# Optimization experiments

Hardware: AMD Instinct MI355X
Metric: run time of the kernel (lower is better)

Reference implementation:

```python
import jax, jax.numpy as jnp
from jax import lax

D_MODEL = 1024
BATCH = 8
SEQ = 2048
DEPTH = 2
DEC_BATCH = 128
DEC_SEQ = 8
PAST_LEN = 2048

N_MIXERS = 2
N_A = (DEPTH + 1) // 2
N_B = DEPTH // 2
RW_HEAD = 64
RW_HEADS = D_MODEL // RW_HEAD
RW_DECAY_LORA = 64
RW_AAA_LORA = 64
RW_GATE_LORA = 160
RW_GN_EPS = 64e-5
ATT_GROUPS = ((128, 1), (512, 4), (2048, 16))
N_GROUPS = 3
ATT_HEADS = 8
ATT_HEAD_DIM = 64
ATT_WIDTH = ATT_HEADS * ATT_HEAD_DIM
ATT_SCALE = ATT_HEAD_DIM ** -0.5
ROT_DIM = ATT_HEAD_DIM // 4
ROPE_THETA = 500000.0
D_FF = 2816
CONV_W = 3
NORM_EPS = 1e-6
F32 = jnp.float32


def rmsnorm(x, g):
    xf = x.astype(F32)
    y = xf * lax.rsqrt(jnp.mean(xf * xf, axis=-1, keepdims=True) + NORM_EPS)
    return (y * g.astype(F32)).astype(x.dtype)


def rope(x, pos):
    half = ROT_DIM // 2
    inv = jnp.power(ROPE_THETA, -jnp.arange(half, dtype=F32) / half)
    ang = pos.astype(F32)[:, None] * inv[None, :]
    cos = jnp.cos(ang)[None, :, None, :]
    sin = jnp.sin(ang)[None, :, None, :]
    xf = x.astype(F32)
    x1, x2 = xf[..., :half], xf[..., half:ROT_DIM]
    out = jnp.concatenate([x1 * cos - x2 * sin, x2 * cos + x1 * sin, xf[..., ROT_DIM:]], axis=-1)
    return out.astype(x.dtype)


def rwkv7_mix(xn, shift_prev, s0, p):
    (mu, wr, wk, wv, wo, w0, w1, w2, a0, a1, a2, g1, g2, k_k, k_a, r_k, lnx_g, lnx_b) = p
    b, t, d = xn.shape
    h, n = RW_HEADS, RW_HEAD
    prev = jnp.concatenate([shift_prev[:, None, :].astype(xn.dtype), xn[:, :-1]], axis=1)
    xx = prev - xn
    xr, xw, xk, xv, xa, xg = [xn + xx * mu[i] for i in range(6)]
    r = xr @ wr
    k = xk @ wk
    v = xv @ wv
    w = -jax.nn.softplus(-(w0 + jnp.tanh(xw @ w1) @ w2)) - 0.5
    a = jax.nn.sigmoid(a0 + (xa @ a1) @ a2)
    g = jax.nn.sigmoid(xg @ g1) @ g2
    heads = lambda z: z.reshape(b, t, h, n).astype(F32)
    kk = heads(k * k_k)
    kk = kk / jnp.maximum(jnp.linalg.norm(kk, axis=-1, keepdims=True), 1e-12)
    k = k * (1 + (a - 1) * k_a)
    r_h, k_h, v_h, a_h = heads(r), heads(k), heads(v), heads(a)
    decay = jnp.exp(-jnp.exp(heads(w)))

    def step(S, inp):
        r_t, d_t, k_t, v_t, kk_t, a_t = inp
        sk = jnp.einsum('bhvk,bhk->bhv', S, kk_t)
        S = (S * d_t[:, :, None, :] - sk[..., None] * (kk_t * a_t)[:, :, None, :]
             + v_t[..., None] * k_t[:, :, None, :])
        return S, jnp.einsum('bhvk,bhk->bhv', S, r_t)

    tm = lambda z: jnp.swapaxes(z, 0, 1)
    s_fin, ys = lax.scan(step, s0.astype(F32),
                         (tm(r_h), tm(decay), tm(k_h), tm(v_h), tm(kk), tm(a_h)))
    y = tm(ys)
    mean = jnp.mean(y, axis=-1, keepdims=True)
    var = jnp.mean(jnp.square(y - mean), axis=-1, keepdims=True)
    y = ((y - mean) * lax.rsqrt(var + RW_GN_EPS)).reshape(b, t, d) * lnx_g + lnx_b
    bonus = jnp.sum(r_h * k_h * r_k, axis=-1, keepdims=True) * v_h
    y = (y + bonus.reshape(b, t, d)).astype(xn.dtype)
    out = (y * g) @ wo
    return out, xn[:, -1], s_fin.astype(s0.dtype)


def dilated_group_prompt(q, k, v, window, dil):
    b, s, h, e = q.shape
    blk = window // dil
    n_sub = s // dil
    nb = -(-n_sub // blk)
    lp = nb * blk

    def sub(z):
        z = z.reshape(b, n_sub, dil, h, e).transpose(0, 2, 1, 3, 4)
        return jnp.pad(z, ((0, 0), (0, 0), (0, lp - n_sub), (0, 0), (0, 0)))

    def band(z):
        z = jnp.pad(sub(z), ((0, 0), (0, 0), (blk, 0), (0, 0), (0, 0))).reshape(b, dil, nb + 1, blk, h, e)
        return jnp.concatenate([z[:, :, :-1], z[:, :, 1:]], axis=3)

    qb = sub(q).reshape(b, dil, nb, blk, h, e)
    kb, vb = band(k), band(v)
    sc = jnp.einsum('bdnqhe,bdnkhe->bdnqhk', qb, kb, preferred_element_type=F32) * ATT_SCALE
    qi = jnp.arange(blk)[:, None]
    kj = jnp.arange(2 * blk)[None, :]
    dist = qi + blk - kj
    kidx = jnp.arange(nb)[:, None, None] * blk + kj[None] - blk
    valid = (dist >= 0)[None] & (dist <= blk)[None] & (kidx >= 0)
    sc = jnp.where(valid[None, None, :, :, None, :], sc, -jnp.inf)
    lse = jax.nn.logsumexp(sc, axis=-1)
    pr = jnp.exp(sc - lse[..., None])
    o = jnp.einsum('bdnqhk,bdnkhe->bdnqhe', pr, vb.astype(F32))
    o = o.reshape(b, dil, lp, h, e)[:, :, :n_sub].transpose(0, 2, 1, 3, 4).reshape(b, s, h, e)
    lse = lse.reshape(b, dil, lp, h)[:, :, :n_sub].transpose(0, 2, 1, 3).reshape(b, s, h)
    return o, lse


def dilated_group_sample(q, k_all, v_all, window, dil, offset):
    t = q.shape[1]
    nk = window // dil + 1
    idx = offset + jnp.arange(t)[:, None] - dil * jnp.arange(nk)[None, :]
    valid = idx >= 0
    idx = jnp.maximum(idx, 0)
    kg = jnp.take(k_all, idx, axis=1)
    vg = jnp.take(v_all, idx, axis=1)
    sc = jnp.einsum('bthe,btjhe->bthj', q, kg, preferred_element_type=F32) * ATT_SCALE
    sc = jnp.where(valid[None, :, None, :], sc, -jnp.inf)
    lse = jax.nn.logsumexp(sc, axis=-1)
    pr = jnp.exp(sc - lse[..., None])
    o = jnp.einsum('bthj,btjhe->bthe', pr, vg.astype(F32))
    return o, lse


def dilated_attention(xn, pos, bufs, wqkv, wo):
    b, t, _ = xn.shape
    qkv = (xn @ wqkv).reshape(b, t, 3, N_GROUPS, ATT_HEADS, ATT_HEAD_DIM)
    outs, lses, new = [], [], []
    for gi in range(N_GROUPS):
        window, dil = ATT_GROUPS[gi]
        q = rope(qkv[:, :, 0, gi], pos)
        k = rope(qkv[:, :, 1, gi], pos)
        v = qkv[:, :, 2, gi]
        if bufs is None:
            o, lse = dilated_group_prompt(q, k, v, window, dil)
            keep = min(window, t)
            new.append(jnp.stack([k[:, t - keep:], v[:, t - keep:]], axis=2))
        else:
            buf = bufs[gi].astype(k.dtype)
            k_all = jnp.concatenate([buf[:, :, 0], k], axis=1)
            v_all = jnp.concatenate([buf[:, :, 1], v], axis=1)
            o, lse = dilated_group_sample(q, k_all, v_all, window, dil, buf.shape[1])
            new.append(jnp.stack([k, v], axis=2))
        outs.append(o)
        lses.append(lse)
    wts = jax.nn.softmax(jnp.stack(lses), axis=0)
    o = jnp.sum(wts[..., None] * jnp.stack(outs), axis=0)
    y = o.reshape(b, t, ATT_WIDTH).astype(xn.dtype) @ wo
    return y, new


def conv_ffn(xn, prev, wup, cw, cb, wdown):
    t = xn.shape[1]
    hid = xn @ wup
    hp = jnp.concatenate([prev.astype(hid.dtype), hid], axis=1)
    c = cb
    for j in range(CONV_W):
        c = c + hp[:, j:j + t] * cw[j]
    gate, val = jnp.split(c, 2, axis=-1)
    out = (jax.nn.gelu(gate, approximate=True) * val) @ wdown
    return out, hp[:, t:]


def run_trunk(x, pos, shift0, wkv0, kv_bufs, conv0, norm_g, rw, at_wqkv, at_wo, ff):
    new_shift, new_wkv, new_conv = [], [], []
    new_kv = [[], [], []]
    ia = 0
    ib = 0
    for layer in range(DEPTH):
        g = norm_g[layer]
        hn = rmsnorm(x, g[0])
        if layer % N_MIXERS == 0:
            mo, sh, st = rwkv7_mix(hn, shift0[ia], wkv0[ia], [p[ia] for p in rw])
            new_shift.append(sh)
            new_wkv.append(st)
            ia += 1
        else:
            bufs = None if kv_bufs is None else [buf[ib] for buf in kv_bufs]
            mo, kvs = dilated_attention(hn, pos, bufs, at_wqkv[ib], at_wo[ib])
            for gi in range(N_GROUPS):
                new_kv[gi].append(kvs[gi])
            ib += 1
        x = x + rmsnorm(mo, g[1])
        hn = rmsnorm(x, g[2])
        fo, cs = conv_ffn(hn, conv0[layer], ff[0][layer], ff[1][layer], ff[2][layer], ff[3][layer])
        new_conv.append(cs)
        x = x + rmsnorm(fo, g[3])
    kv_out = [jnp.stack(kv) for kv in new_kv]
    return x, jnp.stack(new_shift), jnp.stack(new_wkv), kv_out, jnp.stack(new_conv)


def setup_inputs(seed: int = 0) -> dict:
    key = jax.random.key(seed)
    ks = iter(jax.random.split(key, 64))
    nrm = lambda shape, scale=1.0: jax.random.normal(next(ks), shape, F32) * scale
    D = D_MODEL
    H, N = RW_HEADS, RW_HEAD
    F2 = 2 * D_FF
    wl = [min(w, PAST_LEN) for (w, _) in ATT_GROUPS]
    kvshape = lambda L: (N_B, DEC_BATCH, L, 2, ATT_HEADS, ATT_HEAD_DIM)
    return {
        'x_prompt': nrm((BATCH, SEQ, D)),
        'x_sample': nrm((DEC_BATCH, DEC_SEQ, D)),
        'state_shift': nrm((N_A, DEC_BATCH, D)),
        'state_wkv': nrm((N_A, DEC_BATCH, H, N, N), 0.3),
        'cache_kv_w128': nrm(kvshape(wl[0])),
        'cache_kv_w512': nrm(kvshape(wl[1])),
        'cache_kv_w2048': nrm(kvshape(wl[2])),
        'state_conv': nrm((DEPTH, DEC_BATCH, CONV_W - 1, F2)),
        'norm_g': 1.0 + nrm((DEPTH, 4, D), 0.05),
        'rw_mu': jax.random.uniform(next(ks), (N_A, 6, D), F32),
        'rw_wr': nrm((N_A, D, D), D ** -0.5),
        'rw_wk': nrm((N_A, D, D), D ** -0.5),
        'rw_wv': nrm((N_A, D, D), D ** -0.5),
        'rw_wo': nrm((N_A, D, D), D ** -0.5),
        'rw_w0': nrm((N_A, D), 0.5),
        'rw_w1': nrm((N_A, D, RW_DECAY_LORA), D ** -0.5),
        'rw_w2': nrm((N_A, RW_DECAY_LORA, D), 0.3 * RW_DECAY_LORA ** -0.5),
        'rw_a0': nrm((N_A, D), 0.5),
        'rw_a1': nrm((N_A, D, RW_AAA_LORA), D ** -0.5),
        'rw_a2': nrm((N_A, RW_AAA_LORA, D), 0.3 * RW_AAA_LORA ** -0.5),
        'rw_g1': nrm((N_A, D, RW_GATE_LORA), D ** -0.5),
        'rw_g2': nrm((N_A, RW_GATE_LORA, D), RW_GATE_LORA ** -0.5),
        'rw_kk': 0.85 + nrm((N_A, D), 0.05),
        'rw_ka': 1.0 + nrm((N_A, D), 0.05),
        'rw_rk': nrm((N_A, H, N), 0.1),
        'rw_lnx_g': 1.0 + nrm((N_A, D), 0.05),
        'rw_lnx_b': nrm((N_A, D), 0.02),
        'at_wqkv': nrm((N_B, D, 3 * N_GROUPS * ATT_WIDTH), D ** -0.5),
        'at_wo': nrm((N_B, ATT_WIDTH, D), ATT_WIDTH ** -0.5),
        'ff_wup': nrm((DEPTH, D, F2), D ** -0.5),
        'ff_conv_w': nrm((DEPTH, CONV_W, F2), CONV_W ** -0.5),
        'ff_conv_b': nrm((DEPTH, F2), 0.02),
        'ff_wdown': nrm((DEPTH, D_FF, D), D_FF ** -0.5),
    }


def reference(x_prompt, x_sample, state_shift, state_wkv, cache_kv_w128, cache_kv_w512,
              cache_kv_w2048, state_conv, norm_g, rw_mu, rw_wr, rw_wk, rw_wv, rw_wo,
              rw_w0, rw_w1, rw_w2, rw_a0, rw_a1, rw_a2, rw_g1, rw_g2, rw_kk, rw_ka, rw_rk,
              rw_lnx_g, rw_lnx_b, at_wqkv, at_wo, ff_wup, ff_conv_w, ff_conv_b, ff_wdown):
    rw = (rw_mu, rw_wr, rw_wk, rw_wv, rw_wo, rw_w0, rw_w1, rw_w2, rw_a0, rw_a1, rw_a2,
          rw_g1, rw_g2, rw_kk, rw_ka, rw_rk, rw_lnx_g, rw_lnx_b)
    ff = (ff_wup, ff_conv_w, ff_conv_b, ff_wdown)
    dt = x_prompt.dtype
    bp, tp = x_prompt.shape[0], x_prompt.shape[1]
    ts = x_sample.shape[1]
    pos_p = jnp.arange(tp, dtype=jnp.int32)
    y_prompt, p_shift, p_wkv, p_kv, p_conv = run_trunk(
        x_prompt, pos_p,
        jnp.zeros((N_A, bp, D_MODEL), dt),
        jnp.zeros((N_A, bp, RW_HEADS, RW_HEAD, RW_HEAD), dt),
        None,
# ... rest of the reference not shown
```

## Files before the change

kernel.hip:

```cpp
#include <hip/hip_runtime.h>
#include <cstdio>
#include <cstdint>
namespace pg8 {
#define PG8_LAS __attribute__((address_space(3)))
typedef unsigned short bf16_t;
typedef short bf16x8 __attribute__((ext_vector_type(8)));
typedef float f32x4 __attribute__((ext_vector_type(4)));
typedef float f32x2 __attribute__((ext_vector_type(2)));
typedef unsigned u32x4 __attribute__((ext_vector_type(4)));
typedef unsigned u32x2 __attribute__((ext_vector_type(2)));
constexpr int BM = 256, BK = 64, HALF = 128, HTB = HALF * BK * 2  , STAGE_BYTES = 8 * HTB, NXCD = 8, WGM = 8;

__host__ __device__ __forceinline__ int lds_byte(int r, int c) { const int st = (r >> 4) * 2 + (c >> 5), rr = r & 15, cc = c & 31, ob = rr * 64 + cc * 2; return st * 1024 + (ob ^ (((ob >> 9) & 1) << 5)); }
__host__ __device__ __forceinline__ void stage_rc(int b, int& R, int& C) { const int st = b / 1024, sb = b % 1024, swz = sb ^ (((sb >> 9) & 1) << 5); R = (st >> 1) * 16 + swz / 64; C = (st & 1) * 32 + (swz % 64) / 2; }
__host__ __device__ __forceinline__ int perm32(int rho) { const int n = rho >> 4, i = rho & 15; return 8 * (i >> 2) + 4 * n + (i & 3); }

struct Unit { int pm, pn; };
struct Gemm { const bf16_t* A; const bf16_t* Bt; int M, N, K; size_t a_sel_bytes; };

struct StaticOrder {
    int nM, nN, nwg, G, c;
    __host__ __device__ __forceinline__ void init(int M, int N, int G_, int c_) { nM = M / BM; nN = N / BM; nwg = nM * nN; G = G_; c = c_; }
    __host__ __device__ __forceinline__ bool next(int i, Unit& u) const {
        const long L = (long)i * G + c; if (L >= nwg) return false;
// ... 467 lines not shown
#pragma unroll
    for (int j = 0; j < 4; ++j) { const int n = (lane >> 3) + 8 * j; const LAS float* s = scr + (8 * c) * 33 + n;
        v4u o; o.x = pk2(s[0 * 33], s[1 * 33]); o.y = pk2(s[2 * 33], s[3 * 33]); o.z = pk2(s[4 * 33], s[5 * 33]); o.w = pk2(s[6 * 33], s[7 * 33]);
        *(GAS v4u*)(WT + (size_t)(drow0 + n) * ldt + dcol0 + 8 * c) = o; }
    LDS_WAIT(); asm volatile("" ::: "memory");
}
template <bool GLU = false> __device__ __forceinline__ void transpose_mat(const Ctx& C, const float* W, int K, int N, bf16* WT, int ldt, int row_off, int& base, LAS float* scr) {
    const int nblk = N / 32, nit = ((K + 63) / 64) * nblk;
    int start = (C.gw - base) % C.NGW; if (start < 0) start += C.NGW;
    for (int it = start; it < nit; it += C.NGW) { const int kb = it / nblk, nb = it % nblk, n0 = 32 * nb;
        const int drow = GLU ? (n0 < FF ? (n0 / 128) * 256 + (n0 % 128) : ((n0 - FF) / 128) * 256 + 128 + ((n0 - FF) % 128)) : n0;
        transpose_item(W, N, K, WT, ldt, row_off + drow, 64 * kb, 64 * kb, n0, scr, C.lane); }
    base += nit;
}
__device__ __forceinline__ void zero_rows(const Ctx& C, bf16* WT, int ldt, int r0, int r1) {
    const size_t n16 = (size_t)(r1 - r0) * ldt / 8; GAS v4u* p = (GAS v4u*)(WT + (size_t)r0 * ldt);
    for (size_t i = (size_t)C.bid * 512 + C.tid; i < n16; i += (size_t)C.G * 512) p[i] = (v4u){0u, 0u, 0u, 0u};
}

struct In { const float* p[33]; };

__device__ __forceinline__ void p0_prologue(const Ctx& C, const In& in, unsigned char* ws, float* out) {
    LAS float* scr = (LAS float*)(C.lds + RING_OFF + C.wave * 16384);
    bf16* W1CAT = (bf16*)(ws + WS_W1CAT); bf16* WL2 = (bf16*)(ws + WS_WL2);
    int base = 0;
    transpose_mat(C, in.p[10], D, D, W1CAT, D, 0, base, scr);
    transpose_mat(C, in.p[11], D, D, W1CAT, D, 1024, base, scr);
    transpose_mat(C, in.p[12], D, D, W1CAT, D, 2048, base, scr);
    transpose_mat(C, in.p[15], D, 64, W1CAT, D, 3072, base, scr);
    transpose_mat(C, in.p[18], D, 64, W1CAT, D, 3328, base, scr);
    transpose_mat(C, in.p[20], D, 160, W1CAT, D, 3584, base, scr);
    transpose_mat(C, in.p[13], D, D, (bf16*)(ws + WS_WORW), D, 0, base, scr);
    transpose_mat<true>(C, in.p[29], D, F2, (bf16*)(ws + WS_WUP0), D, 0, base, scr);
    transpose_mat<true>(C, in.p[29] + (size_t)D * F2, D, F2, (bf16*)(ws + WS_WUP1), D, 0, base, scr);
    transpose_mat(C, in.p[32], FF, D, (bf16*)(ws + WS_WDN0), FF, 0, base, scr);
    transpose_mat(C, in.p[32] + (size_t)FF * D, FF, D, (bf16*)(ws + WS_WDN1), FF, 0, base, scr);
    transpose_mat(C, in.p[27], D, NQKV, (bf16*)(ws + WS_WQKV), D, 0, base, scr);
    transpose_mat(C, in.p[28], AW, D, (bf16*)(ws + WS_WOAT), AW, 0, base, scr);
    zero_rows(C, W1CAT, D, 3072 + 64, 3328); zero_rows(C, W1CAT, D, 3328 + 64, 3584); zero_rows(C, W1CAT, D, 3584 + 160, 3840);
    { const float* w2 = in.p[16]; const float* a2 = in.p[19]; const float* g2 = in.p[21];
      for (int idx = C.bid * 512 + C.tid; idx < 48 * 3072; idx += C.G * 512) { const int kc = idx / 3072, n = idx % 3072, k0 = 8 * kc; float v[8];
#pragma unroll
          for (int j = 0; j < 8; ++j) { const int k = k0 + j; float x = 0.f;
              if (n < 1024) { if (k < 64) x = w2[(size_t)k * D + n]; }
              else if (n < 2048) { if (k >= 64 && k < 128) x = a2[(size_t)(k - 64) * D + (n - 1024)]; }
              else { if (k >= 128 && k < 288) x = g2[(size_t)(k - 128) * D + (n - 2048)]; }
              v[j] = x; }
          v4u o; o.x = pk2(v[0], v[1]); o.y = pk2(v[2], v[3]); o.z = pk2(v[4], v[5]); o.w = pk2(v[6], v[7]);
          *(GAS v4u*)(WL2 + (size_t)n * 384 + k0) = o; } }
    { float* rope = (float*)(ws + WS_ROPE);
      for (int idx = C.bid * 512 + C.tid; idx < 2056 * 8; idx += C.G * 512) { const int pos = idx >> 3, i = idx & 7;
          const double c = i == 0 ? 0.15915494309189535 : i == 1 ? 0.03086376340470123 : i == 2 ? 0.005985185712713705 : i == 3 ? 0.001160663641240061 :
                           i == 4 ? 0.00022507907903927653 : i == 5 ? 4.364795279280289e-05 : i == 6 ? 8.464330808241401e-06 : 1.6414262627950345e-06;
          const double rev = (double)pos * c; const float fr = (float)(rev - __builtin_floor(rev));
          rope[2 * idx] = __builtin_amdgcn_cosf(fr); rope[2 * idx + 1] = __builtin_amdgcn_sinf(fr); } }
    { const float* g0 = in.p[8]; const float* mu = in.p[9]; bf16* XM = (bf16*)(ws + WS_XM);
      for (int m = C.gw; m < M; m += C.NGW) {
          const bool pr = m < MP; const int t = pr ? (m & (PT - 1)) : ((m - MP) & (STN - 1)), b = pr ? (m >> 11) : ((m - MP) >> 3);
          const float* xr = pr ? in.p[0] + (size_t)m * D : in.p[1] + (size_t)(m - MP) * D;
          f32x4 v[4], pv[4]; float ss = 0.f, ps = 0.f;
#pragma unroll
          for (int j = 0; j < 4; ++j) { v[j] = *(const GAS f32x4*)(xr + 4 * C.lane + 256 * j); ss += (v[j].x * v[j].x + v[j].y * v[j].y) + (v[j].z * v[j].z + v[j].w * v[j].w); }
          if (t > 0) {
#pragma unroll
              for (int j = 0; j < 4; ++j) { pv[j] = *(const GAS f32x4*)(xr - D + 4 * C.lane + 256 * j); ps += (pv[j].x * pv[j].x + pv[j].y * pv[j].y) + (pv[j].z * pv[j].z + pv[j].w * pv[j].w); }
          } else {
#pragma unroll
              for (int j = 0; j < 4; ++j) pv[j] = pr ? (f32x4){0.f, 0.f, 0.f, 0.f} : *(const GAS f32x4*)(in.p[2] + (size_t)b * D + 4 * C.lane + 256 * j);
          }
          const float rs = 1.0f / sqrtf(wave_sum(ss) * (1.f / D) + NORM_EPS), prs = 1.0f / sqrtf(wave_sum(ps) * (1.f / D) + NORM_EPS);
          const bool last = pr ? (t == PT - 1) : (t == STN - 1);
#pragma unroll
          for (int j = 0; j < 4; ++j) { const int col = 4 * C.lane + 256 * j; const f32x4 g = *(const GAS f32x4*)(g0 + col);
              const f32x4 hn = v[j] * rs * g; const f32x4 hp = t > 0 ? pv[j] * prs * g : pv[j]; const f32x4 xx = hp - hn;
              if (last) *(GAS f32x4*)(out + (pr ? O_PSHIFT : O_SSHIFT) + (size_t)b * D + col) = hn;
#pragma unroll
              for (int i = 0; i < 6; ++i) { const f32x4 mm = *(const GAS f32x4*)(mu + i * D + col); const f32x4 r = hn + xx * mm;
                  const int slot = i == 1 ? 3 : (i == 2 ? 1 : (i == 3 ? 2 : i));
                  v2u o; o.x = pk2(r.x, r.y); o.y = pk2(r.z, r.w); *(GAS v2u*)(XM + (size_t)slot * M * D + (size_t)m * D + col) = o; } }
      } }
}

constexpr int SC_OPS = 0, SC_OPS_BYTES = 16 * 16 * 20 * 4, SC_VV = 2 * SC_OPS_BYTES, SC_VV_BYTES = 16 * 32 * 4, SC_YB = SC_VV + 2 * SC_VV_BYTES, SC_YB_BYTES = 16 * 32 * 4;
template <bool PROMPT> __device__ __forceinline__ void scan_unit(const Ctx& C, const In& in, unsigned char* ws, float* out, int b, int h, int vh) {
    constexpr int T = PROMPT ? PT : STN, NCH = PROMPT ? PT / 16 : 1, NT = PROMPT ? 16 : 8;
    const float* Rb = (const float*)(ws + WS_R); const float* Kb = (const float*)(ws + WS_K); const float* Vb = (const float*)(ws + WS_V);
    const float* Db = (const float*)(ws + WS_DC); const float* Ab = (const float*)(ws + WS_AA); float* Yb = (float*)(ws + WS_Y); float* Bon = (float*)(ws + WS_BONUS);
    const int row = C.tid >> 4, p = C.tid & 15, vrow = 32 * vh + row;
    const size_t tok0 = PROMPT ? (size_t)b * PT : (size_t)MP + (size_t)b * STN;
    const int col = h * 64 + C.lane;
    const float ka = in.p[23][col], kkw = in.p[22][col], rk = in.p[24][col];
    LAS float* OPS = (LAS float*)(C.lds + SC_OPS); LAS float* VV = (LAS float*)(C.lds + SC_VV); LAS float* YB = (LAS float*)(C.lds + SC_YB);
    f32x4 S;
    if (PROMPT) S = (f32x4){0.f, 0.f, 0.f, 0.f};
    else S = *(const GAS f32x4*)(in.p[3] + (((size_t)b * RH + h) * 64 + vrow) * 64 + 4 * p);
    float lr[2], lk[2], lv[2], ld[2], la[2];
#define SC_LOAD(c) do { _Pragma("unroll") for (int s = 0; s < 2; ++s) { const int tl = C.wave + 8 * s; if (tl < NT) { const size_t o = (tok0 + (size_t)(c) * 16 + tl) * D + col; \
        lr[s] = Rb[o]; lk[s] = Kb[o]; lv[s] = Vb[o]; ld[s] = Db[o]; la[s] = Ab[o]; } } } while (0)
#define SC_STORE(c, buf) do { _Pragma("unroll") for (int s = 0; s < 2; ++s) { const int tl = C.wave + 8 * s; if (tl < NT) { \
        const float kp = lk[s] * (1.0f + (la[s] - 1.0f) * ka), kr = lk[s] * kkw; const float n2 = wave_sum(kr * kr); const float kn = kr / fmaxf(sqrtf(n2), 1e-12f); \
        const float bon = wave_sum(lr[s] * kp * rk); \
        LAS float* o = OPS + (buf) * (SC_OPS_BYTES / 4) + ((tl * 16 + (C.lane >> 2)) * 20) + (C.lane & 3); \
        o[0] = kn; o[4] = ld[s]; o[8] = kp; o[12] = lr[s]; o[16] = kn * la[s]; \
        if ((C.lane >> 5) == vh) VV[(buf) * (SC_VV_BYTES / 4) + tl * 32 + (C.lane & 31)] = lv[s]; \
        if (vh == 0 && C.lane == 0) Bon[(tok0 + (size_t)(c) * 16 + tl) * 16 + h] = bon; } } } while (0)
    SC_LOAD(0); SC_STORE(0, 0);
    __syncthreads();
    for (int c = 0; c < NCH; ++c) {
        const int buf = c & 1;
        if (c + 1 < NCH) SC_LOAD(c + 1);
        float ykeep = 0.f;
        const LAS f32x4* op = (const LAS f32x4*)(OPS + buf * (SC_OPS_BYTES / 4) + p * 20);
        const LAS float* vvp = VV + buf * (SC_VV_BYTES / 4) + row;
#pragma unroll
        for (int tl = 0; tl < NT; ++tl) {
            const f32x4 kk = op[tl * 80 + 0], dd = op[tl * 80 + 1], kp = op[tl * 80 + 2], rr = op[tl * 80 + 3], kka = op[tl * 80 + 4]; const float vv = vvp[tl * 32];
            float sk = (S.x * kk.x + S.y * kk.y) + (S.z * kk.z + S.w * kk.w);
            sk = row16_sum(sk);
            S.x = S.x * dd.x + (vv * kp.x - sk * kka.x); S.y = S.y * dd.y + (vv * kp.y - sk * kka.y); S.z = S.z * dd.z + (vv * kp.z - sk * kka.z); S.w = S.w * dd.w + (vv * kp.w - sk * kka.w);
            float y = (S.x * rr.x + S.y * rr.y) + (S.z * rr.z + S.w * rr.w);
            y = row16_sum(y);
            ykeep = (p == tl) ? y : ykeep;
        }
        if (p < NT) YB[buf * (SC_YB_BYTES / 4) + p * 32 + row] = ykeep;
        if (c + 1 < NCH) SC_STORE(c + 1, buf ^ 1);
        __syncthreads();
        { const int tl = C.tid >> 5, rr = C.tid & 31; if (tl < NT) Yb[(tok0 + (size_t)c * 16 + tl) * D + h * 64 + 32 * vh + rr] = YB[buf * (SC_YB_BYTES / 4) + tl * 32 + rr]; }
    }
#undef SC_LOAD
#undef SC_STORE
    *(GAS f32x4*)(out + (PROMPT ? O_PWKV : O_SWKV) + (((size_t)b * RH + h) * 64 + vrow) * 64 + 4 * p) = S;
    __syncthreads();
}
__device__ __forceinline__ void scan_phase(const Ctx& C, const In& in, unsigned char* ws, float* out) {
    for (int u = C.bid; u < PB * RH * 2; u += C.G) scan_unit<true>(C, in, ws, out, u >> 5, (u >> 1) & 15, u & 1);
    for (int u = C.bid; u < SBN * RH * 2; u += C.G) scan_unit<false>(C, in, ws, out, u >> 5, (u >> 1) & 15, u & 1);
}
__device__ __forceinline__ void scan_post_phase(const Ctx& C, const In& in, unsigned char* ws) {
    const float* Yb = (const float*)(ws + WS_Y); const float* Vb = (const float*)(ws + WS_V); const float* Gb = (const float*)(ws + WS_GG); const float* Bon = (const float*)(ws + WS_BONUS);
    bf16* YG = (bf16*)(ws + WS_YG); const float* lg = in.p[25]; const float* lb = in.p[26];
    for (int m = C.gw; m < M; m += C.NGW) {
#pragma unroll
        for (int j = 0; j < 4; ++j) { const int col = 4 * C.lane + 256 * j, head = 4 * j + (C.lane >> 4); const size_t o = (size_t)m * D + col;
            const f32x4 y = *(const GAS f32x4*)(Yb + o); const float mean = row16_sum((y.x + y.y) + (y.z + y.w)) * (1.f / 64.f);
            const f32x4 d = y - mean; const float var = row16_sum((d.x * d.x + d.y * d.y) + (d.z * d.z + d.w * d.w)) * (1.f / 64.f);
            const float rs = 1.0f / sqrtf(var + GN_EPS), bon = Bon[(size_t)m * 16 + head];
            const f32x4 vv = *(const GAS f32x4*)(Vb + o), gg = *(const GAS f32x4*)(Gb + o), g4 = *(const GAS f32x4*)(lg + col), b4 = *(const GAS f32x4*)(lb + col);
            const f32x4 r = (d * rs * g4 + b4 + vv * bon) * gg;
            v2u w; w.x = pk2(r.x, r.y); w.y = pk2(r.z, r.w); *(GAS v2u*)(YG + o) = w; }
    }
}
__device__ __forceinline__ void rowwise_phase(const Ctx& C, const In& in, const float* xin, const float* mo, const float* g1, float* xout, const float* g2, bf16* xn) {
    for (int m = C.gw; m < M; m += C.NGW) {
        const float* xr = xin ? xin + (size_t)m * D : (m < MP ? in.p[0] + (size_t)m * D : in.p[1] + (size_t)(m - MP) * D);
        f32x4 a[4], x[4]; float ss = 0.f;
#pragma unroll
        for (int j = 0; j < 4; ++j) { a[j] = *(const GAS f32x4*)(mo + (size_t)m * D + 4 * C.lane + 256 * j); x[j] = *(const GAS f32x4*)(xr + 4 * C.lane + 256 * j);
            ss += (a[j].x * a[j].x + a[j].y * a[j].y) + (a[j].z * a[j].z + a[j].w * a[j].w); }
        const float rs = 1.0f / sqrtf(wave_sum(ss) * (1.f / D) + NORM_EPS); float s2 = 0.f;
#pragma unroll
        for (int j = 0; j < 4; ++j) { const int col = 4 * C.lane + 256 * j; x[j] = x[j] + a[j] * rs * *(const GAS f32x4*)(g1 + col);
            *(GAS f32x4*)(xout + (size_t)m * D + col) = x[j]; s2 += (x[j].x * x[j].x + x[j].y * x[j].y) + (x[j].z * x[j].z + x[j].w * x[j].w); }
        if (xn) { const float r2 = 1.0f / sqrtf(wave_sum(s2) * (1.f / D) + NORM_EPS);
#pragma unroll
            for (int j = 0; j < 4; ++j) { const int col = 4 * C.lane + 256 * j; const f32x4 r = x[j] * r2 * *(const GAS f32x4*)(g2 + col);
                v2u w; w.x = pk2(r.x, r.y); w.y = pk2(r.z, r.w); *(GAS v2u*)(xn + (size_t)m * D + col) = w; } }
    }
}
__device__ __forceinline__ float gelu_tanh(float x) { const float u = 0.7978845608028654f * (x + 0.044715f * x * x * x); return 0.5f * x * (1.0f + fast_tanh(u)); }
__device__ __forceinline__ void unpack8(const v4u w, float* f) { f[0] = bflo(w.x); f[1] = bfhi(w.x); f[2] = bflo(w.y); f[3] = bfhi(w.y); f[4] = bflo(w.z); f[5] = bfhi(w.z); f[6] = bflo(w.w); f[7] = bfhi(w.w); }
__device__ __forceinline__ void fixup_phase(const Ctx& C, unsigned char* ws, const float* cw, const float* cb, const float* sc) {
    const float* HALO = (const float*)(ws + WS_HID); const float* RAWS = (const float*)(ws + WS_HID + 8 * MiB); bf16* ACT = (bf16*)(ws + WS_ACT);
    constexpr int NC4 = FF / 4, NPROMPT = 56 * 2 * NC4, NSAMPLE = SBN * 2 * NC4;
    for (int idx = C.bid * 512 + C.tid; idx < NPROMPT + NSAMPLE; idx += C.G * 512) {
        const float *p0[2], *p1[2], *p2[2]; int c; size_t orow;
        if (idx < NPROMPT) { const int q = idx / NC4, r = q & 1, pi = q >> 1, pm = (pi / 7) * 8 + 1 + (pi % 7); c = (idx % NC4) * 4; orow = (size_t)pm * 256 + r;
#pragma unroll
            for (int s = 0; s < 2; ++s) { const size_t co = (size_t)s * FF + c; p0[s] = HALO + ((size_t)pm * 4 + r) * F2 + co;
                p1[s] = HALO + (r == 1 ? ((size_t)pm * 4 + 0) : ((size_t)(pm - 1) * 4 + 3)) * F2 + co; p2[s] = HALO + ((size_t)(pm - 1) * 4 + (r == 0 ? 2 : 3)) * F2 + co; }
        } else { const int q = (idx - NPROMPT) / NC4, t = q & 1, b = q >> 1, rs = b * 8 + t; c = ((idx - NPROMPT) % NC4) * 4; orow = (size_t)MP + rs;
#pragma unroll
            for (int s = 0; s < 2; ++s) { const size_t co = (size_t)s * FF + c; p0[s] = RAWS + (size_t)rs * F2 + co;
                p1[s] = t == 0 ? sc + ((size_t)b * 2 + 1) * F2 + co : RAWS + (size_t)(rs - 1) * F2 + co; p2[s] = sc + ((size_t)b * 2 + t) * F2 + co; }
        }
        f32x4 cv[2];
#pragma unroll
        for (int s = 0; s < 2; ++s) { const size_t co = (size_t)s * FF + c; const f32x4 h0 = *(const GAS f32x4*)p0[s], h1 = *(const GAS f32x4*)p1[s], h2 = *(const GAS f32x4*)p2[s];
            cv[s] = *(const GAS f32x4*)(cb + co) + *(const GAS f32x4*)(cw + co) * h2 + *(const GAS f32x4*)(cw + F2 + co) * h1 + *(const GAS f32x4*)(cw + 2 * F2 + co) * h0; }
        v2u o; o.x = pk2(gelu_tanh(cv[0].x) * cv[1].x, gelu_tanh(cv[0].y) * cv[1].y); o.y = pk2(gelu_tanh(cv[0].z) * cv[1].z, gelu_tanh(cv[0].w) * cv[1].w);
        *(GAS v2u*)(ACT + orow * FF + c) = o; }
}

constexpr float QSCALE = 0.125f * 1.4426950408889634f;
__device__ __forceinline__ void rope_phase(const Ctx& C, const In& in, unsigned char* ws, float* out) {
    bf16* QKV = (bf16*)(ws + WS_QKV); const float* rope = (const float*)(ws + WS_ROPE);
    for (int m = C.gw; m < M; m += C.NGW) {
        const bool pr = m < MP; const int t = pr ? (m & (PT - 1)) : ((m - MP) & 7), b = pr ? (m >> 11) : ((m - MP) >> 3), pos = pr ? t : PT + t;
        bf16* rowp = QKV + (size_t)m * NQKV;
        f32x4 cs0 = *(const GAS f32x4*)(rope + (size_t)pos * 16), cs1 = *(const GAS f32x4*)(rope + (size_t)pos * 16 + 4), cs2 = *(const GAS f32x4*)(rope + (size_t)pos * 16 + 8), cs3 = *(const GAS f32x4*)(rope + (size_t)pos * 16 + 12);
        const float cc[8] = {cs0.x, cs0.z, cs1.x, cs1.z, cs2.x, cs2.z, cs3.x, cs3.z}, sn[8] = {cs0.y, cs0.w, cs1.y, cs1.w, cs2.y, cs2.w, cs3.y, cs3.w};
#pragma unroll
        for (int it = 0; it < 9; ++it) {
            const int c8 = C.lane + 64 * it, col0 = 8 * c8, s = col0 / 1536, rem = col0 % 1536, g = rem / 512, h = (rem % 512) / 64, e0 = rem % 64;
            const v4u own = *(const GAS v4u*)(rowp + col0);
            const bool rot = (s < 2) && (e0 < 16);
            v4u par = own; if (rot) par = *(const GAS v4u*)(rowp + col0 + (e0 == 0 ? 8 : -8));
            float x[8], y[8], o[8]; unpack8(own, x); unpack8(par, y);
#pragma unroll
            for (int i = 0; i < 8; ++i) o[i] = !rot ? x[i] : (e0 == 0 ? x[i] * cc[i] - y[i] * sn[i] : x[i] * cc[i] + y[i] * sn[i]);
            if (s == 0) {
#pragma unroll
                for (int i = 0; i < 8; ++i) o[i] *= QSCALE; }
            if (s < 2) { v4u w; w.x = pk2(o[0], o[1]); w.y = pk2(o[2], o[3]); w.z = pk2(o[4], o[5]); w.w = pk2(o[6], o[7]); *(GAS v4u*)(rowp + col0) = w; }
            if (s >= 1) {
                const int L = g == 0 ? 128 : (g == 1 ? 512 : 2048); float* dst = nullptr;
                if (pr) { const int j = t - (PT - L); if (j >= 0) dst = out + (g == 0 ? O_PKV128 : (g == 1 ? O_PKV512 : O_PKV2048)) + ((((size_t)b * L + j) * 2 + (s - 1)) * 8 + h) * 64 + e0; }
                else dst = out + (g == 0 ? O_SKV128 : (g == 1 ? O_SKV512 : O_SKV2048)) + ((((size_t)b * 8 + t) * 2 + (s - 1)) * 8 + h) * 64 + e0;
                if (dst) { *(GAS f32x4*)dst = (f32x4){o[0], o[1], o[2], o[3]}; *(GAS f32x4*)(dst + 4) = (f32x4){o[4], o[5], o[6], o[7]}; } }
        }
// ... 22 lines not shown
__device__ __forceinline__ void pattn_compute(const Ctx& C, unsigned char* ws, const PUnit& u) {
    const bf16* QKV = (const bf16*)(ws + WS_QKV); bf16* OG = (bf16*)(ws + WS_OG); float* LSE = (float*)(ws + WS_LSE);
    const int Dl = u.g == 0 ? 1 : (u.g == 1 ? 4 : 16), q16 = C.lane & 15, g4 = C.lane >> 4, qi = 16 * C.wave + q16;
    const size_t qrow = (size_t)u.b * PT + u.res + Dl * (u.n * 128 + qi);
    const bf16* qp = QKV + qrow * NQKV + u.g * 512 + u.h * 64;
    const bf16x8 qf0 = *(const GAS bf16x8*)(qp + 8 * g4), qf1 = *(const GAS bf16x8*)(qp + 32 + 8 * g4);
    f32x4 sc[16];
    const LAS unsigned char* kbase = C.lds + AT_K + q16 * AT_RS + g4 * 16;
#pragma unroll
    for (int T = 0; T < 16; ++T) { const bf16x8 k0 = *(const LAS bf16x8*)(kbase + T * 16 * AT_RS), k1 = *(const LAS bf16x8*)(kbase + T * 16 * AT_RS + 64);
        f32x4 a = __builtin_amdgcn_mfma_f32_16x16x32_bf16(k0, qf0, (f32x4){0.f, 0.f, 0.f, 0.f}, 0, 0, 0); sc[T] = __builtin_amdgcn_mfma_f32_16x16x32_bf16(k1, qf1, a, 0, 0, 0); }
    const int klo = (u.n == 0 && qi < 128) ? 128 : qi; float mx = -1e30f;
#pragma unroll
    for (int T = 0; T < 16; ++T)
#pragma unroll
        for (int j = 0; j < 4; ++j) { const int kj = 16 * T + 4 * g4 + j; const bool ok = kj >= klo && kj <= qi + 128; sc[T][j] = ok ? sc[T][j] : -1e30f; mx = fmaxf(mx, sc[T][j]); }
    mx = fmaxf(mx, __shfl_xor(mx, 16)); mx = fmaxf(mx, __shfl_xor(mx, 32));
    float sum = 0.f;
#pragma unroll
    for (int T = 0; T < 16; ++T)
#pragma unroll
        for (int j = 0; j < 4; ++j) { const float p = __builtin_amdgcn_exp2f(sc[T][j] - mx); sc[T][j] = p; sum += p; }
    sum += __shfl_xor(sum, 16); sum += __shfl_xor(sum, 32);
    f32x4 oa[4] = {(f32x4){0.f, 0.f, 0.f, 0.f}, (f32x4){0.f, 0.f, 0.f, 0.f}, (f32x4){0.f, 0.f, 0.f, 0.f}, (f32x4){0.f, 0.f, 0.f, 0.f}};
    const LAS unsigned char* vbase = C.lds + AT_V + (4 * g4 + (q16 >> 2)) * AT_RS + (q16 & 3) * 8;
#pragma unroll
    for (int s = 0; s < 8; ++s) {
        pg8::u32x4 pw; pw.x = pg8::cvt_pk_bf16(sc[2 * s][0], sc[2 * s][1]); pw.y = pg8::cvt_pk_bf16(sc[2 * s][2], sc[2 * s][3]); pw.z = pg8::cvt_pk_bf16(sc[2 * s + 1][0], sc[2 * s + 1][1]); pw.w = pg8::cvt_pk_bf16(sc[2 * s + 1][2], sc[2 * s + 1][3]);
        const bf16x8 pf = __builtin_bit_cast(bf16x8, pw);
#pragma unroll
        for (int c = 0; c < 4; ++c) { const s16x4 lo = lds_tr16(vbase + (32 * s) * AT_RS + c * 32), hi = lds_tr16(vbase + (32 * s + 16) * AT_RS + c * 32);
            const bf16x8 vf = (bf16x8){lo[0], lo[1], lo[2], lo[3], hi[0], hi[1], hi[2], hi[3]};
            oa[c] = __builtin_amdgcn_mfma_f32_16x16x32_bf16(vf, pf, oa[c], 0, 0, 0); }
    }
    const float inv = 1.0f / sum;
    bf16* op = OG + ((size_t)u.g * M + qrow) * AW + u.h * 64 + 4 * g4;
#pragma unroll
    for (int c = 0; c < 4; ++c) { v2u w; w.x = pk2(oa[c][0] * inv, oa[c][1] * inv); w.y = pk2(oa[c][2] * inv, oa[c][3] * inv); *(GAS v2u*)(op + 16 * c) = w; }
    if (g4 == 0) LSE[((size_t)u.g * M + qrow) * 8 + u.h] = mx + __builtin_amdgcn_logf(sum);
}
__device__ __forceinline__ void sattn_unit(const Ctx& C, const float* cache_g, unsigned char* ws, const float* out, int b, int g, int h) {
    const bf16* QKV = (const bf16*)(ws + WS_QKV); bf16* OG = (bf16*)(ws + WS_OG); float* LSE = (float*)(ws + WS_LSE);
    const int L = g == 0 ? 128 : (g == 1 ? 512 : 2048), Dl = g == 0 ? 1 : (g == 1 ? 4 : 16), i = C.wave, d16 = C.lane & 15, sub = C.lane >> 4;
    const size_t qrow = (size_t)MP + (size_t)b * 8 + i;
    const v2u qw = *(const GAS v2u*)(QKV + qrow * NQKV + g * 512 + h * 64 + 4 * d16);
    const f32x4 q = (f32x4){bflo(qw.x), bfhi(qw.x), bflo(qw.y), bfhi(qw.y)};
    const float* cache = cache_g + (size_t)b * L * 1024 + h * 64 + 4 * d16;
    const float* fresh = out + (g == 0 ? O_SKV128 : (g == 1 ? O_SKV512 : O_SKV2048)) + (size_t)b * 8 * 1024 + h * 64 + 4 * d16;
    float s[33]; float mx = -1e30f;
#pragma unroll
    for (int it = 0; it < 33; ++it) { const int j = 4 * it + sub; const bool ok = j <= 128; const int idx = L + i - Dl * (ok ? j : 0);
        const float* kp = idx >= L ? fresh + (size_t)(idx - L) * 1024 : cache + (size_t)idx * 1024;
        const f32x4 kv = *(const GAS f32x4*)kp;
        float d = (q.x * kv.x + q.y * kv.y) + (q.z * kv.z + q.w * kv.w); d = row16_sum(d);
        s[it] = ok ? d : -1e30f; mx = fmaxf(mx, s[it]); }
    mx = fmaxf(mx, __shfl_xor(mx, 16)); mx = fmaxf(mx, __shfl_xor(mx, 32));
    float sum = 0.f; f32x4 o = (f32x4){0.f, 0.f, 0.f, 0.f};
#pragma unroll
    for (int it = 0; it < 33; ++it) { const int j = 4 * it + sub; const bool ok = j <= 128; const int idx = L + i - Dl * (ok ? j : 0);
        const float* vp = (idx >= L ? fresh + (size_t)(idx - L) * 1024 : cache + (size_t)idx * 1024) + 512;
        const f32x4 vv = *(const GAS f32x4*)vp; const float p = __builtin_amdgcn_exp2f(s[it] - mx); sum += p; o = o + vv * p; }
    sum += __shfl_xor(sum, 16); sum += __shfl_xor(sum, 32);
#pragma unroll
    for (int e = 0; e < 4; ++e) { o[e] += __shfl_xor(o[e], 16); o[e] += __shfl_xor(o[e], 32); }
    if (sub == 0) { const float inv = 1.0f / sum; v2u w; w.x = pk2(o.x * inv, o.y * inv); w.y = pk2(o.z * inv, o.w * inv);
        *(GAS v2u*)(OG + ((size_t)g * M + qrow) * AW + h * 64 + 4 * d16) = w;
        if (d16 == 0) LSE[((size_t)g * M + qrow) * 8 + h] = mx + __builtin_amdgcn_logf(sum); }
}
typedef const __attribute__((address_space(4))) In* KInP;
__device__ __forceinline__ void attn_phase(const Ctx& C, KInP kp, unsigned char* ws, float* out) {
    const bf16* QKV = (const bf16*)(ws + WS_QKV);
    constexpr int NPU = PB * 8 * 48;
    v4u kr[4], vr[4];
    int u = C.bid;
    if (u < NPU) { const PUnit pu = punit(u); pattn_load(C, QKV, pu, kr, vr); }
    for (; u < NPU; u += C.G) {
        const PUnit pu = punit(u);
        pattn_store_lds(C, kr, vr);
        __syncthreads();
        if (u + C.G < NPU) { const PUnit nu = punit(u + C.G); pattn_load(C, QKV, nu, kr, vr); }
        pattn_compute(C, ws, pu);
        __syncthreads();
    }
    for (int su = C.bid; su < SBN * 3 * 8; su += C.G) { const int h = su & 7, b = (su >> 3) & 127, g = su >> 10; const float* cache_g = kp->p[4 + (2 - g)];
        sattn_unit(C, cache_g, ws, out, b, 2 - g, h); }
}
__device__ __forceinline__ void merge_phase(const Ctx& C, unsigned char* ws) {
    const bf16* OG = (const bf16*)(ws + WS_OG); const float* LSE = (const float*)(ws + WS_LSE); bf16* OM = (bf16*)(ws + WS_OM);
    for (int idx = C.bid * 512 + C.tid; idx < M * 64; idx += C.G * 512) { const int m = idx >> 6, c8 = idx & 63, h = c8 >> 3;
        const float l0 = LSE[((size_t)0 * M + m) * 8 + h], l1 = LSE[((size_t)1 * M + m) * 8 + h], l2 = LSE[((size_t)2 * M + m) * 8 + h];
        const float mx = fmaxf(l0, fmaxf(l1, l2)); float w0 = __builtin_amdgcn_exp2f(l0 - mx), w1 = __builtin_amdgcn_exp2f(l1 - mx), w2 = __builtin_amdgcn_exp2f(l2 - mx);
        const float inv = 1.0f / (w0 + w1 + w2); w0 *= inv; w1 *= inv; w2 *= inv;
        float a[8], b[8], c[8];
        unpack8(*(const GAS v4u*)(OG + ((size_t)0 * M + m) * AW + 8 * c8), a); unpack8(*(const GAS v4u*)(OG + ((size_t)1 * M + m) * AW + 8 * c8), b); unpack8(*(const GAS v4u*)(OG + ((size_t)2 * M + m) * AW + 8 * c8), c);
        float o[8];
#pragma unroll
        for (int e = 0; e < 8; ++e) o[e] = w0 * a[e] + w1 * b[e] + w2 * c[e];
        v4u w; w.x = pk2(o[0], o[1]); w.y = pk2(o[2], o[3]); w.z = pk2(o[4], o[5]); w.w = pk2(o[6], o[7]);
        *(GAS v4u*)(OM + (size_t)m * AW + 8 * c8) = w; }
}

#ifndef MK_ONE_LAUNCH
#define MK_ONE_LAUNCH 1
#endif
#ifndef REP_MASK
#define REP_MASK 0
#endif
#ifndef ONLY
#define ONLY -1
#endif
constexpr int N_PHASES = 21;
struct Args { In in; float* out; unsigned char* ws; int ph_lo, ph_hi; };
typedef const __attribute__((address_space(4))) In* KIn;
__device__ __forceinline__ KIn launder_kernarg() { unsigned long long p = (unsigned long long)__builtin_amdgcn_kernarg_segment_ptr(); asm volatile("" : "+s"(p)); return (KIn)p; }
#define IN_LOAD() In in; { KIn kp_ = launder_kernarg(); _Pragma("unroll") for (int i_ = 0; i_ < 33; ++i_) in.p[i_] = kp_->p[i_]; }
#define GEMM_PHASE(EPI, Aoff, Boff, Nn, Kk, ASEL, ...) { pg8::Gemm g{(const bf16*)(ws + (Aoff)), (const bf16*)(ws + (Boff)), M, (Nn), (Kk), (ASEL)}; pg8::StaticOrder S; S.init(M, (Nn), C.G, C.bid); \
        pg8::EPI E{__VA_ARGS__}; pg8::gemm_phase<pg8::EPI, pg8::StaticOrder, true, true>(ring, g, S, E); }
#define DOWN_PHASE(Boff, layer) GEMM_PHASE(EpiF32, WS_ACT, Boff, D, FF, 0, (float*)(ws + WS_MO), D)
#define FIX_PHASE(layer) { IN_LOAD(); fixup_phase(C, ws, in.p[30] + (size_t)(layer) * 3 * F2, in.p[31] + (size_t)(layer) * F2, in.p[7] + (size_t)(layer) * SBN * 2 * F2); }
#define UP_PHASE(Boff, layer) { IN_LOAD(); GEMM_PHASE(EpiConv, WS_XN, Boff, F2, D, 0, (bf16*)(ws + WS_ACT), (float*)(ws + WS_HID), (float*)(ws + WS_HID + 8 * MiB), out + O_PCONV + (size_t)(layer) * PB * 2 * F2, out + O_SCONV + (size_t)(layer) * SBN * 2 * F2, \
        in.p[30] + (size_t)(layer) * 3 * F2, in.p[31] + (size_t)(layer) * F2, (LAS float*)(C.lds + EX_OFF)) }

#define PBODY_0 { IN_LOAD(); p0_prologue(C, in, ws, out); }
#define PBODY_1 GEMM_PHASE(EpiG1, WS_XM, WS_W1CAT, 3840, D, RB16, (float*)(ws + WS_R), (bf16*)(ws + WS_L2A))
#define PBODY_2 { IN_LOAD(); GEMM_PHASE(EpiL2, WS_L2A, WS_WL2, 3072, 384, 0, (float*)(ws + WS_DC), in.p[14], in.p[17]) }
#define PBODY_3 { IN_LOAD(); scan_phase(C, in, ws, out); }
#define PBODY_4 { IN_LOAD(); scan_post_phase(C, in, ws); }
#define PBODY_5 GEMM_PHASE(EpiF32, WS_YG, WS_WORW, D, D, 0, (float*)(ws + WS_MO), D)
#define PBODY_6 { IN_LOAD(); rowwise_phase(C, in, nullptr, (const float*)(ws + WS_MO), in.p[8] + 1 * D, (float*)(ws + WS_X1), in.p[8] + 2 * D, (bf16*)(ws + WS_XN)); }
#define PBODY_7 UP_PHASE(WS_WUP0, 0)
#define PBODY_8 FIX_PHASE(0)
#define PBODY_9 DOWN_PHASE(WS_WDN0, 0)
#define PBODY_10 { IN_LOAD(); rowwise_phase(C, in, (const float*)(ws + WS_X1), (const float*)(ws + WS_MO), in.p[8] + 3 * D, (float*)(ws + WS_X2), in.p[8] + 4 * D, (bf16*)(ws + WS_XN)); }
#define PBODY_11 GEMM_PHASE(EpiBf16, WS_XN, WS_WQKV, NQKV, D, 0, (bf16*)(ws + WS_QKV), NQKV)
#define PBODY_12 { IN_LOAD(); rope_phase(C, in, ws, out); }
#define PBODY_13 { attn_phase(C, launder_kernarg(), ws, out); }
#define PBODY_14 { merge_phase(C, ws); }
#define PBODY_15 GEMM_PHASE(EpiF32, WS_OM, WS_WOAT, D, AW, 0, (float*)(ws + WS_MO), D)
#define PBODY_16 { IN_LOAD(); rowwise_phase(C, in, (const float*)(ws + WS_X2), (const float*)(ws + WS_MO), in.p[8] + 5 * D, (float*)(ws + WS_X3), in.p[8] + 6 * D, (bf16*)(ws + WS_XN)); }
#define PBODY_17 UP_PHASE(WS_WUP1, 1)
#define PBODY_18 FIX_PHASE(1)
#define PBODY_19 DOWN_PHASE(WS_WDN1, 1)
#define PBODY_20 { IN_LOAD(); rowwise_phase(C, in, (const float*)(ws + WS_X3), (const float*)(ws + WS_MO), in.p[8] + 7 * D, out + O_YP, nullptr, nullptr); }

__global__ void __launch_bounds__(NWAVES * 64, 2) fwd(Args args) {
    extern __shared__ __attribute__((aligned(16))) unsigned char lds[];
    Ctx C; C.lds = (LAS unsigned char*)lds; C.tid = threadIdx.x; C.lane = C.tid & 63; C.wave = __builtin_amdgcn_readfirstlane(C.tid >> 6);
    C.G = gridDim.x; C.bid = blockIdx.x; C.gw = C.bid * NWAVES + C.wave; C.NGW = C.G * NWAVES;
    unsigned char* ws = args.ws; float* out = args.out;
    volatile LAS unsigned* MISC = (volatile LAS unsigned*)(C.lds + MISC_OFF);
    for (int u = C.tid; u < (LDS_BYTES - LDSCTL_OFF) / 4; u += NWAVES * 64) ((LAS unsigned*)(C.lds + LDSCTL_OFF))[u] = 0u;
    __syncthreads();
    XcdBarrier bar; bar.bar = (unsigned*)(ws + WS_CTL) + CW_BAR; bar.x = 0; bar.st = nullptr;
    const int lo = args.ph_lo, hi = args.ph_hi;
    if (hi - lo > 1) bar = xcd_barrier_post((unsigned*)(ws + WS_CTL) + CW_BAR, MISC + 8);
    LAS unsigned char* ring = C.lds + RING_OFF;
#define IN(k) ((ONLY < 0 || ONLY == (k)) && lo <= (k) && (k) < hi)
#define PHASE(k) if (IN(k)) PBODY_##k if (IN(k) && ((REP_MASK >> (k)) & 1)) { if (hi - lo > 1) xcd_barrier(bar); PBODY_##k } if (IN(k) && IN((k) + 1)) xcd_barrier(bar);
    PHASE(0) PHASE(1) PHASE(2) PHASE(3) PHASE(4) PHASE(5) PHASE(6) PHASE(7) PHASE(8) PHASE(9) PHASE(10) PHASE(11) PHASE(12) PHASE(13) PHASE(14) PHASE(15) PHASE(16) PHASE(17) PHASE(18) PHASE(19) PHASE(20)
#undef IN
#undef PHASE
}

extern "C" void kernel_launch(void* const* d_in, const int* in_sizes, int n_in, void* d_out, int out_size, void* d_ws, size_t ws_size, hipStream_t stream) {
    static int grid = 0;
    if (grid == 0) {
// ... 21 lines not shown
```

Baseline: 2.825 ms.

## Pipeline RWKV scan across units and vectorize staging loads

Folds the prompt and sample scan units into one per-block work stream, so the next unit's first chunk is prefetched and staged while the current unit computes. This removes the pipeline drain and the extra barrier at every unit boundary. Staging now uses f32x4 global loads, with wave reductions replaced by row16 reductions, and a dedicated thread group loads the values. It also adds an ATTN_REP_SAMPLE loop around sample attention, which defaults to 1 and looks like a timing probe. The cost is more register pressure and more complex control flow.

```diff
diff --git a/kernel.hip b/kernel.hip
--- a/kernel.hip
+++ b/kernel.hip
@@ -573,59 +573,58 @@
 }
 
 constexpr int SC_OPS = 0, SC_OPS_BYTES = 16 * 16 * 20 * 4, SC_VV = 2 * SC_OPS_BYTES, SC_VV_BYTES = 16 * 32 * 4, SC_YB = SC_VV + 2 * SC_VV_BYTES, SC_YB_BYTES = 16 * 32 * 4;
-template <bool PROMPT> __device__ __forceinline__ void scan_unit(const Ctx& C, const In& in, unsigned char* ws, float* out, int b, int h, int vh) {
-    constexpr int T = PROMPT ? PT : STN, NCH = PROMPT ? PT / 16 : 1, NT = PROMPT ? 16 : 8;
+struct ScanItem { size_t tok; int b, h, vh, nt; bool prompt, first, last, valid; };
+__device__ __forceinline__ ScanItem scan_item(int q, int bid, int G) {
+    ScanItem it; const int npu = (PB * RH * 2 - bid + G - 1) / G, npi = npu > 0 ? npu * 128 : 0;
+    if (q < npi) { const int u = bid + (q >> 7) * G, c = q & 127; it.b = u >> 5; it.h = (u >> 1) & 15; it.vh = u & 1; it.tok = (size_t)it.b * PT + 16 * c; it.nt = 16; it.prompt = true; it.first = c == 0; it.last = c == 127; it.valid = true; }
+    else { const int su = bid + (q - npi) * G; it.valid = su < SBN * RH * 2; it.b = su >> 5; it.h = (su >> 1) & 15; it.vh = su & 1; it.tok = (size_t)MP + (size_t)it.b * STN; it.nt = 8; it.prompt = false; it.first = true; it.last = true; }
+    return it;
+}
+__device__ __forceinline__ void scan_phase(const Ctx& C, const In& in, unsigned char* ws, float* out) {
     const float* Rb = (const float*)(ws + WS_R); const float* Kb = (const float*)(ws + WS_K); const float* Vb = (const float*)(ws + WS_V);
     const float* Db = (const float*)(ws + WS_DC); const float* Ab = (const float*)(ws + WS_AA); float* Yb = (float*)(ws + WS_Y); float* Bon = (float*)(ws + WS_BONUS);
-    const int row = C.tid >> 4, p = C.tid & 15, vrow = 32 * vh + row;
-    const size_t tok0 = PROMPT ? (size_t)b * PT : (size_t)MP + (size_t)b * STN;
-    const int col = h * 64 + C.lane;
-    const float ka = in.p[23][col], kkw = in.p[22][col], rk = in.p[24][col];
+    const int row = C.tid >> 4, p = C.tid & 15;
     LAS float* OPS = (LAS float*)(C.lds + SC_OPS); LAS float* VV = (LAS float*)(C.lds + SC_VV); LAS float* YB = (LAS float*)(C.lds + SC_YB);
-    f32x4 S;
-    if (PROMPT) S = (f32x4){0.f, 0.f, 0.f, 0.f};
-    else S = *(const GAS f32x4*)(in.p[3] + (((size_t)b * RH + h) * 64 + vrow) * 64 + 4 * p);
-    float lr[2], lk[2], lv[2], ld[2], la[2];
-#define SC_LOAD(c) do { _Pragma("unroll") for (int s = 0; s < 2; ++s) { const int tl = C.wave + 8 * s; if (tl < NT) { const size_t o = (tok0 + (size_t)(c) * 16 + tl) * D + col; \
-        lr[s] = Rb[o]; lk[s] = Kb[o]; lv[s] = Vb[o]; ld[s] = Db[o]; la[s] = Ab[o]; } } } while (0)
-#define SC_STORE(c, buf) do { _Pragma("unroll") for (int s = 0; s < 2; ++s) { const int tl = C.wave + 8 * s; if (tl < NT) { \
-        const float kp = lk[s] * (1.0f + (la[s] - 1.0f) * ka), kr = lk[s] * kkw; const float n2 = wave_sum(kr * kr); const float kn = kr / fmaxf(sqrtf(n2), 1e-12f); \
-        const float bon = wave_sum(lr[s] * kp * rk); \
-        LAS float* o = OPS + (buf) * (SC_OPS_BYTES / 4) + ((tl * 16 + (C.lane >> 2)) * 20) + (C.lane & 3); \
-        o[0] = kn; o[4] = ld[s]; o[8] = kp; o[12] = lr[s]; o[16] = kn * la[s]; \
-        if ((C.lane >> 5) == vh) VV[(buf) * (SC_VV_BYTES / 4) + tl * 32 + (C.lane & 31)] = lv[s]; \
-        if (vh == 0 && C.lane == 0) Bon[(tok0 + (size_t)(c) * 16 + tl) * 16 + h] = bon; } } } while (0)
-    SC_LOAD(0); SC_STORE(0, 0);
+    const bool stg = C.tid < 256, stv = C.tid >= 256 && C.tid < 384; const int vt = (C.tid - 256) >> 3, vq = (C.tid - 256) & 7;
+    f32x4 lr, lk, ld, la, lv, Snext; lr = lk = ld = la = lv = Snext = (f32x4){0.f, 0.f, 0.f, 0.f};
+#define SC_FETCH(it) do { if ((it).valid) { \
+        if (stg && row < (it).nt) { const size_t o = ((it).tok + row) * D + (it).h * 64 + 4 * p; lr = *(const GAS f32x4*)(Rb + o); lk = *(const GAS f32x4*)(Kb + o); ld = *(const GAS f32x4*)(Db + o); la = *(const GAS f32x4*)(Ab + o); } \
+        if (stv && vt < (it).nt) lv = *(const GAS f32x4*)(Vb + ((it).tok + vt) * D + (it).h * 64 + 32 * (it).vh + 4 * vq); \
+        if ((it).first && !(it).prompt) Snext = *(const GAS f32x4*)(in.p[3] + ((((size_t)(it).b * RH + (it).h) * 64 + 32 * (it).vh + row) * 64 + 4 * p)); } } while (0)
+#define SC_STAGE(it, buf) do { if ((it).valid) { \
+        if (stg && row < (it).nt) { const int col = (it).h * 64 + 4 * p; const f32x4 ka = *(const GAS f32x4*)(in.p[23] + col), kw = *(const GAS f32x4*)(in.p[22] + col), rk = *(const GAS f32x4*)(in.p[24] + col); \
+            const f32x4 kp = lk * (1.0f + (la - 1.0f) * ka), kr = lk * kw; const float n2 = row16_sum((kr.x * kr.x + kr.y * kr.y) + (kr.z * kr.z + kr.w * kr.w)); \
+            const f32x4 kn = kr * (1.0f / fmaxf(sqrtf(n2), 1e-12f)); const f32x4 rb = lr * kp * rk; const float bon = row16_sum((rb.x + rb.y) + (rb.z + rb.w)); \
+            LAS f32x4* o = (LAS f32x4*)(OPS + (buf) * (SC_OPS_BYTES / 4) + (row * 16 + p) * 20); o[0] = kn; o[1] = ld; o[2] = kp; o[3] = lr; o[4] = kn * la; \
+            if ((it).vh == 0 && p == 0) Bon[((it).tok + row) * 16 + (it).h] = bon; } \
+        if (stv && vt < (it).nt) *(LAS f32x4*)(VV + (buf) * (SC_VV_BYTES / 4) + vt * 32 + 4 * vq) = lv; } } while (0)
+#define SC_STEP(tl) do { const f32x4 kk = op[(tl) * 80 + 0], dd = op[(tl) * 80 + 1], kp = op[(tl) * 80 + 2], rr = op[(tl) * 80 + 3], kka = op[(tl) * 80 + 4]; const float vv = vvp[(tl) * 32]; \
+        float sk = (S.x * kk.x + S.y * kk.y) + (S.z * kk.z + S.w * kk.w); sk = row16_sum(sk); \
+        S.x = S.x * dd.x + (vv * kp.x - sk * kka.x); S.y = S.y * dd.y + (vv * kp.y - sk * kka.y); S.z = S.z * dd.z + (vv * kp.z - sk * kka.z); S.w = S.w * dd.w + (vv * kp.w - sk * kka.w); \
+        float y = (S.x * rr.x + S.y * rr.y) + (S.z * rr.z + S.w * rr.w); y = row16_sum(y); ykeep = (p == (tl)) ? y : ykeep; } while (0)
+    ScanItem cur = scan_item(0, C.bid, C.G);
+    if (!cur.valid) return;
+    SC_FETCH(cur); SC_STAGE(cur, 0);
+    f32x4 S = cur.prompt ? (f32x4){0.f, 0.f, 0.f, 0.f} : Snext;
     __syncthreads();
-    for (int c = 0; c < NCH; ++c) {
-        const int buf = c & 1;
-        if (c + 1 < NCH) SC_LOAD(c + 1);
+    for (int q = 0; cur.valid; ++q) {
+        const int buf = q & 1; const ScanItem nxt = scan_item(q + 1, C.bid, C.G);
+        SC_FETCH(nxt);
         float ykeep = 0.f;
-        const LAS f32x4* op = (const LAS f32x4*)(OPS + buf * (SC_OPS_BYTES / 4) + p * 20);
-        const LAS float* vvp = VV + buf * (SC_VV_BYTES / 4) + row;
-#pragma unroll
-        for (int tl = 0; tl < NT; ++tl) {
-            const f32x4 kk = op[tl * 80 + 0], dd = op[tl * 80 + 1], kp = op[tl * 80 + 2], rr = op[tl * 80 + 3], kka = op[tl * 80 + 4]; const float vv = vvp[tl * 32];
-            float sk = (S.x * kk.x + S.y * kk.y) + (S.z * kk.z + S.w * kk.w);
-            sk = row16_sum(sk);
-            S.x = S.x * dd.x + (vv * kp.x - sk * kka.x); S.y = S.y * dd.y + (vv * kp.y - sk * kka.y); S.z = S.z * dd.z + (vv * kp.z - sk * kka.z); S.w = S.w * dd.w + (vv * kp.w - sk * kka.w);
-            float y = (S.x * rr.x + S.y * rr.y) + (S.z * rr.z + S.w * rr.w);
-            y = row16_sum(y);
-            ykeep = (p == tl) ? y : ykeep;
-        }
-        if (p < NT) YB[buf * (SC_YB_BYTES / 4) + p * 32 + row] = ykeep;
-        if (c + 1 < NCH) SC_STORE(c + 1, buf ^ 1);
+        const LAS f32x4* op = (const LAS f32x4*)(OPS + buf * (SC_OPS_BYTES / 4) + p * 20); const LAS float* vvp = VV + buf * (SC_VV_BYTES / 4) + row;
+        SC_STEP(0); SC_STEP(1); SC_STEP(2); SC_STEP(3); SC_STEP(4); SC_STEP(5); SC_STEP(6); SC_STEP(7);
+        if (cur.nt == 16) { SC_STEP(8); SC_STEP(9); SC_STEP(10); SC_STEP(11); SC_STEP(12); SC_STEP(13); SC_STEP(14); SC_STEP(15); }
+        if (p < cur.nt) YB[buf * (SC_YB_BYTES / 4) + p * 32 + row] = ykeep;
+        if (cur.last) *(GAS f32x4*)(out + (cur.prompt ? O_PWKV : O_SWKV) + ((((size_t)cur.b * RH + cur.h) * 64 + 32 * cur.vh + row) * 64 + 4 * p)) = S;
+        SC_STAGE(nxt, buf ^ 1);
+        if (nxt.valid && nxt.first) S = nxt.prompt ? (f32x4){0.f, 0.f, 0.f, 0.f} : Snext;
         __syncthreads();
-        { const int tl = C.tid >> 5, rr = C.tid & 31; if (tl < NT) Yb[(tok0 + (size_t)c * 16 + tl) * D + h * 64 + 32 * vh + rr] = YB[buf * (SC_YB_BYTES / 4) + tl * 32 + rr]; }
-    }
-#undef SC_LOAD
-#undef SC_STORE
-    *(GAS f32x4*)(out + (PROMPT ? O_PWKV : O_SWKV) + (((size_t)b * RH + h) * 64 + vrow) * 64 + 4 * p) = S;
-    __syncthreads();
-}
-__device__ __forceinline__ void scan_phase(const Ctx& C, const In& in, unsigned char* ws, float* out) {
-    for (int u = C.bid; u < PB * RH * 2; u += C.G) scan_unit<true>(C, in, ws, out, u >> 5, (u >> 1) & 15, u & 1);
-    for (int u = C.bid; u < SBN * RH * 2; u += C.G) scan_unit<false>(C, in, ws, out, u >> 5, (u >> 1) & 15, u & 1);
+        { const int tl = C.tid >> 5, rr = C.tid & 31; if (tl < cur.nt) Yb[(cur.tok + tl) * D + cur.h * 64 + 32 * cur.vh + rr] = YB[buf * (SC_YB_BYTES / 4) + tl * 32 + rr]; }
+        cur = nxt;
+    }
+#undef SC_FETCH
+#undef SC_STAGE
+#undef SC_STEP
 }
 __device__ __forceinline__ void scan_post_phase(const Ctx& C, const In& in, unsigned char* ws) {
     const float* Yb = (const float*)(ws + WS_Y); const float* Vb = (const float*)(ws + WS_V); const float* Gb = (const float*)(ws + WS_GG); const float* Bon = (const float*)(ws + WS_BONUS);
@@ -814,6 +813,10 @@
         pattn_compute(C, ws, pu);
         __syncthreads();
     }
+#ifndef ATTN_REP_SAMPLE
+#define ATTN_REP_SAMPLE 1
+#endif
+    for (int rep_ = 0; rep_ < ATTN_REP_SAMPLE; ++rep_)
     for (int su = C.bid; su < SBN * 3 * 8; su += C.G) { const int h = su & 7, b = (su >> 3) & 127, g = su >> 10; const float* cache_g = kp->p[4 + (2 - g)];
         sattn_unit(C, cache_g, ws, out, b, 2 - g, h); }
 }
```

Measured after the change: 2.663 ms. -5.7%, faster.
